# Kernel optimization log

Measured on AMD Instinct MI355X. Metric: run time of the kernel, lower is better.

Reference implementation:

```python
import math
import jax
import jax.numpy as jnp
from jax import lax
import numpy as np

D_MODEL = 1024
BATCH = 2
SEQ = 8192
DEPTH = 1
DEC_BATCH = 32
DEC_SEQ = 8
PAST_LEN = 8192

ATT_GROUPS = ((128, 1), (512, 4), (2048, 16))
N_GROUPS = 3
ATT_HEADS = 4
ATT_DH = 128
ATT_W = ATT_HEADS * ATT_DH
Q_ATT = N_GROUPS * ATT_W
BAND_BLK = 128
REL_BUCKETS = 32
REL_MAX_DIST = 2048
HG_HEADS = 4
HG_DK = 128
HG_DV = 128
HG_W = HG_HEADS * HG_DK
HG_VW = HG_HEADS * HG_DV
HG_CHUNK = 64
MEM_TOKENS = 256
MEM_HEADS = 4
MEM_DH = 128
MEM_W = MEM_HEADS * MEM_DH
D_FF = 4 * D_MODEL
CONV_W = 3
NORM_EPS = 1e-6
NEG_INF = -1e30
IN_SPLITS = (Q_ATT, Q_ATT, Q_ATT, HG_W, HG_W, HG_VW, HG_VW, MEM_W, D_MODEL, D_MODEL, D_MODEL)
IN_COLS = 3 * Q_ATT + 2 * HG_W + 2 * HG_VW + MEM_W + 3 * D_MODEL


def rms_norm(x, gain):
    xf = x.astype(jnp.float32)
    y = xf * lax.rsqrt(jnp.mean(xf * xf, axis=-1, keepdims=True) + NORM_EPS)
    return (y * gain.astype(jnp.float32)).astype(x.dtype)


def rel_bucket(dist):
    max_exact = REL_BUCKETS // 2
    d = jnp.maximum(dist, 1).astype(jnp.float32)
    large = max_exact + (jnp.log(d / max_exact) / math.log(REL_MAX_DIST / max_exact)
                         * (REL_BUCKETS - max_exact)).astype(jnp.int32)
    large = jnp.minimum(large, REL_BUCKETS - 1)
    return jnp.where(dist < max_exact, dist, large)


def group_lag_bias(rel_bias, g):
    window, dil = ATT_GROUPS[g]
    dist = jnp.arange(window // dil + 1, dtype=jnp.int32) * dil
    table = rel_bias[rel_bucket(dist)].astype(jnp.float32)
    return table[:, g * ATT_HEADS:(g + 1) * ATT_HEADS].T


def masked_softmax_parts(logits, valid):
    logits = jnp.where(valid, logits, NEG_INF)
    m = jnp.max(logits, axis=-1, keepdims=True)
    p = jnp.exp(logits - m)
    s = jnp.sum(p, axis=-1, keepdims=True)
    return p / s, s, m


def dilated_group_prompt(q, k, v, bias_lag, window, dil):
    B, S, H, Dh = q.shape
    n_lags = window // dil
    span = dil * BAND_BLK
    s_pad = -(-S // span) * span
    L = s_pad // dil
    nb = L // BAND_BLK

    def to_blocks(t):
        t = jnp.pad(t.astype(jnp.float32), ((0, 0), (0, s_pad - S), (0, 0), (0, 0)))
        t = t.reshape(B, L, dil, H, Dh).transpose(0, 2, 3, 1, 4)
        return t.reshape(B, dil, H, nb, BAND_BLK, Dh)

    def with_prev(t):
        prev = jnp.pad(t, ((0, 0), (0, 0), (0, 0), (1, 0), (0, 0), (0, 0)))[:, :, :, :-1]
        return jnp.concatenate([prev, t], axis=4)

    qb = to_blocks(q)
    kb = with_prev(to_blocks(k))
    vb = with_prev(to_blocks(v))
    qi = jnp.arange(BAND_BLK)[:, None]
    kj = jnp.arange(2 * BAND_BLK)[None, :]
    lag = BAND_BLK + qi - kj
    in_band = (lag >= 0) & (lag <= n_lags)
    blk = jnp.arange(nb)[:, None, None]
    valid = in_band[None] & ((blk > 0) | (kj >= BAND_BLK)[None])
    bias = bias_lag[:, jnp.clip(lag, 0, n_lags)]
    logits = (jnp.einsum('brhnqd,brhnkd->brhnqk', qb, kb) / math.sqrt(Dh)
              + bias[None, None, :, None])
    p, s, m = masked_softmax_parts(logits, valid[None, None, None])
    o = jnp.einsum('brhnqk,brhnkd->brhnqd', p, vb)
    lse = (m + jnp.log(s))[..., 0]
    o = o.reshape(B, dil, H, L, Dh).transpose(0, 3, 1, 2, 4).reshape(B, s_pad, H, Dh)[:, :S]
    lse = lse.reshape(B, dil, H, L).transpose(0, 3, 1, 2).reshape(B, s_pad, H)[:, :S]
    return o, lse


def dilated_group_sample(q, k_ctx, v_ctx, bias_lag, window, dil, n_past):
    T, Dh = q.shape[1], q.shape[3]
    n_lags = window // dil
    idx = n_past + jnp.arange(T)[:, None] - dil * jnp.arange(n_lags + 1)[None, :]
    valid = idx >= 0
    idx = jnp.maximum(idx, 0)
    kg = k_ctx.astype(jnp.float32)[:, idx]
    vg = v_ctx.astype(jnp.float32)[:, idx]
    logits = (jnp.einsum('bthd,btjhd->bhtj', q.astype(jnp.float32), kg) / math.sqrt(Dh)
              + bias_lag[:, None, :])
    p, s, m = masked_softmax_parts(logits, valid[None, None])
    o = jnp.einsum('bhtj,btjhd->bthd', p, vg)
    lse = (m + jnp.log(s))[..., 0].transpose(0, 2, 1)
    return o, lse


def dilated_attention(q, k, v, bias_lags, win_bufs):
    outs, lses, new_bufs = [], [], []
    for g, (window, dil) in enumerate(ATT_GROUPS):
        qg, kg, vg = q[:, :, g], k[:, :, g], v[:, :, g]
        if win_bufs is None:
            o, lse = dilated_group_prompt(qg, kg, vg, bias_lags[g], window, dil)
            kv = jnp.stack([kg, vg], axis=2)[:, -min(window, qg.shape[1]):]
        else:
            buf = win_bufs[g]
            n_past = buf.shape[1]
            k_ctx = jnp.concatenate([buf[:, :, 0].astype(kg.dtype), kg], axis=1)
            v_ctx = jnp.concatenate([buf[:, :, 1].astype(vg.dtype), vg], axis=1)
            o, lse = dilated_group_sample(qg, k_ctx, v_ctx, bias_lags[g], window, dil, n_past)
            kv = jnp.stack([k_ctx, v_ctx], axis=2)[:, -n_past:]
        outs.append(o)
        lses.append(lse)
        new_bufs.append(kv)
    w = jax.nn.softmax(jnp.stack(lses), axis=0)
    o = jnp.einsum('gbth,gbthd->bthd', w, jnp.stack(outs))
    return o, new_bufs


def hgrn2_recurrence(q, f_logit, i, lb, state0):
    f32 = jnp.float32
    B, T, H, Dk = q.shape
    Dv = i.shape[-1]
    f = lb + (1.0 - lb) * jax.nn.sigmoid(f_logit.astype(f32))
    g = jnp.log(f)
    k = 1.0 - f
    C = min(HG_CHUNK, T)
    t_pad = -(-T // C) * C
    n = t_pad // C

    def chunks(t):
        t = jnp.pad(t.astype(f32), ((0, 0), (0, t_pad - T), (0, 0), (0, 0)))
        return t.reshape(B, n, C, H, t.shape[-1]).transpose(1, 0, 3, 2, 4)

    causal = (jnp.arange(C)[:, None] >= jnp.arange(C)[None, :])[:, :, None]

    def step(S, inp):
        qc, gc, kc, vc = inp
        G = jnp.cumsum(gc, axis=2)
        o_inter = jnp.einsum('bhtk,bhkv->bhtv', qc * jnp.exp(G), S)
        diff = G[:, :, :, None, :] - G[:, :, None, :, :]
        decay = jnp.where(causal, jnp.exp(jnp.minimum(diff, 0.0)), 0.0)
        scores = jnp.einsum('bhtk,bhsk,bhtsk->bhts', qc, kc, decay)
        o_intra = jnp.einsum('bhts,bhsv->bhtv', scores, vc)
        G_end = G[:, :, -1:, :]
        S_new = (jnp.exp(G_end[:, :, 0, :, None]) * S
                 + jnp.einsum('bhsk,bhsv->bhkv', kc * jnp.exp(G_end - G), vc))
        return S_new, o_inter + o_intra

    S_fin, o = lax.scan(step, state0.astype(f32), (chunks(q), chunks(g), chunks(k), chunks(i)))
    o = o.transpose(1, 0, 3, 2, 4).reshape(B, t_pad, H, Dv)[:, :T]
    return o, S_fin


def memory_attention(q, mem_k, mem_v):
    logits = jnp.einsum('bthd,bmhd->bhtm', q.astype(jnp.float32), mem_k.astype(jnp.float32)) / math.sqrt(MEM_DH)
    p = jax.nn.softmax(logits, axis=-1)
    return jnp.einsum('bhtm,bmhd->bthd', p, mem_v.astype(jnp.float32))


def memory_kv(mem, gain, w_kv):
    B, M, _ = mem.shape
    return (rms_norm(mem, gain) @ w_kv).reshape(B, M, 2, MEM_HEADS, MEM_DH)


def token_mixer(h, win_bufs, hg_state0, mem_k, mem_v, bias_lags, lb,
                w_in, b_in, hg_norm, w_br_att, w_br_hg, w_br_mem, w_out):
    B, T, _ = h.shape
    dt = h.dtype
    offsets = np.cumsum(IN_SPLITS)[:-1].tolist()
    proj = h @ w_in + b_in
    q_a, k_a, v_a, hq, hf, hi, hgate, mq, ga, gh, gm = jnp.split(proj, offsets, axis=-1)
    att_shape = (B, T, N_GROUPS, ATT_HEADS, ATT_DH)
    att_o, new_win = dilated_attention(q_a.reshape(att_shape), k_a.reshape(att_shape),
                                       v_a.reshape(att_shape), bias_lags, win_bufs)
    hg_o, hg_state = hgrn2_recurrence(hq.reshape(B, T, HG_HEADS, HG_DK), hf.reshape(B, T, HG_HEADS, HG_DK),
                                      hi.reshape(B, T, HG_HEADS, HG_DV), lb.reshape(HG_HEADS, HG_DK), hg_state0)
    hg_o = rms_norm(hg_o, hg_norm) * jax.nn.sigmoid(hgate.reshape(B, T, HG_HEADS, HG_DV).astype(jnp.float32))
    mem_o = memory_attention(mq.reshape(B, T, MEM_HEADS, MEM_DH), mem_k, mem_v)
    merged = (jax.nn.sigmoid(ga) * (att_o.reshape(B, T, ATT_W).astype(dt) @ w_br_att)
              + jax.nn.sigmoid(gh) * (hg_o.reshape(B, T, HG_VW).astype(dt) @ w_br_hg)
              + jax.nn.sigmoid(gm) * (mem_o.reshape(B, T, MEM_W).astype(dt) @ w_br_mem))
    return merged @ w_out, new_win, hg_state


def conv_ffn(h, conv_buf, w_a, w_b, conv_w, conv_b, w_d):
    T = h.shape[1]
    a = h @ w_a
    ctx = jnp.concatenate([conv_buf.astype(a.dtype), a], axis=1)
    c = conv_b
    for j in range(CONV_W):
        c = c + ctx[:, j:j + T] * conv_w[j]
    y = (jax.nn.silu(c) * (h @ w_b)) @ w_d
    return y, ctx[:, -(CONV_W - 1):]


def decoder_layer(x, win_bufs, hg_state0, conv_buf0, mem_k, mem_v, bias_lags, lb,
                  norm_mix_pre, norm_mix_post, w_in, b_in, hg_norm, w_br_att, w_br_hg, w_br_mem, w_out,
                  norm_ffn_pre, norm_ffn_post, w_ffn_a, w_ffn_b, ffn_conv_w, ffn_conv_b, w_ffn_d):
    mix, new_win, hg_state = token_mixer(rms_norm(x, norm_mix_pre), win_bufs, hg_state0, mem_k, mem_v,
                                         bias_lags, lb, w_in, b_in, hg_norm, w_br_att, w_br_hg, w_br_mem, w_out)
    x = x + rms_norm(mix, norm_mix_post)
    f, conv_buf = conv_ffn(rms_norm(x, norm_ffn_pre), conv_buf0, w_ffn_a, w_ffn_b, ffn_conv_w, ffn_conv_b, w_ffn_d)
    x = x + rms_norm(f, norm_ffn_post)
    return x, new_win, hg_state, conv_buf


def setup_inputs(seed: int = 0) -> dict:
    key = jax.random.key(seed)
    keys = iter(jax.random.split(key, 40))

    def nrm(shape, scale=1.0):
        return jax.random.normal(next(keys), shape, jnp.float32) * scale

    def gain(shape):
        return 1.0 + nrm(shape, 0.05)

    win_lens = [min(w, PAST_LEN) for w, _ in ATT_GROUPS]
    return {
        'x_prompt': nrm((BATCH, SEQ, D_MODEL)),
        'x_sample': nrm((DEC_BATCH, DEC_SEQ, D_MODEL)),
        'mem_prompt': nrm((BATCH, MEM_TOKENS, D_MODEL)),
        'cache_win1_kv': nrm((DEPTH, DEC_BATCH, win_lens[0], 2, ATT_HEADS, ATT_DH)),
        'cache_win2_kv': nrm((DEPTH, DEC_BATCH, win_lens[1], 2, ATT_HEADS, ATT_DH)),
        'cache_win3_kv': nrm((DEPTH, DEC_BATCH, win_lens[2], 2, ATT_HEADS, ATT_DH)),
        'cache_mem_kv': nrm((DEPTH, DEC_BATCH, MEM_TOKENS, 2, MEM_HEADS, MEM_DH)),
        'state_hgrn': nrm((DEPTH, DEC_BATCH, HG_HEADS, HG_DK, HG_DV), 0.5),
        'state_ffn_conv': nrm((DEPTH, DEC_BATCH, CONV_W - 1, D_FF)),
        'rel_bias': nrm((REL_BUCKETS, N_GROUPS * ATT_HEADS), 0.5),
# ... rest of the reference not shown
```

## Files before the change

### kernel.hip

```cpp
#include <hip/hip_runtime.h>
#include <cstdio>
#include <cstdint>

#ifndef PROBE_SEL
#define PROBE_SEL 63
#endif
#ifndef PROBE_REPEAT
#define PROBE_REPEAT (-1)
#endif
#ifndef MIX1_SEL
#define MIX1_SEL 63
#endif
#ifndef MK_ONE_LAUNCH
#define MK_ONE_LAUNCH 1
#endif

namespace {
typedef unsigned short bf16_t;
typedef short bf16x8 __attribute__((ext_vector_type(8)));
typedef float f32x4 __attribute__((ext_vector_type(4)));
typedef float f32x2 __attribute__((ext_vector_type(2)));
typedef unsigned u32x4 __attribute__((ext_vector_type(4)));
typedef unsigned u32x2 __attribute__((ext_vector_type(2)));

// ... 614 lines not shown
    float* qs = ks + 1024;
    float* is_ = qs + 1024;
    float* part = is_ + 1024;
    float* osq = part + 512;
    const int tid = threadIdx.x, lane = tid & 63, wave = tid >> 6;
    const bf16_t* PROJ = (const bf16_t*)(P.ws + WS_PROJ); const float* LB = (const float*)(P.ws + WS_TAB) + 3 * 4 * 132;
    __syncthreads();
    for (int idx = tid; idx < 1024; idx += NTHR) { const int t = idx >> 7, k = idx & 127; const bf16_t* pr = PROJ + (size_t)(MP + sb * 8 + t) * NIN + h * 128 + k;
        const float lb = LB[h * 128 + k]; const float f = lb + (1.0f - lb) * sigmoidf_(bf2f(pr[C_HF]));
        fs[idx] = f; ks[idx] = 1.0f - f; qs[idx] = bf2f(pr[C_HQ]); is_[idx] = bf2f(pr[C_HI]); }
    const int v = tid & 127, kq = tid >> 7;
    const float* s_in = P.in[7] + ((size_t)(sb * 4 + h) * 128) * 128; float* s_out = P.out + O_SHG + ((size_t)(sb * 4 + h) * 128) * 128;
    float S[32];
#pragma unroll
    for (int i = 0; i < 32; ++i) S[i] = s_in[(size_t)(kq * 32 + i) * 128 + v];
    __syncthreads();
    const float gain = P.in[15][v];
    for (int t = 0; t < 8; ++t) {
        const float iv = is_[t * 128 + v]; float po = 0.f;
#pragma unroll
        for (int i = 0; i < 32; ++i) { const int k = kq * 32 + i; S[i] = fs[t * 128 + k] * S[i] + ks[t * 128 + k] * iv; po += S[i] * qs[t * 128 + k]; }
        part[kq * 128 + v] = po;
        __syncthreads();
        if (tid < 128) { const float o = (part[v] + part[128 + v]) + (part[256 + v] + part[384 + v]);
            const float ss = wave_sum(o * o); if (lane == 0) osq[wave] = ss;
            part[v] = o; }
        __syncthreads();
        if (tid < 128) { const float o = part[v]; const float r = rsqrtf((osq[0] + osq[1]) * (1.0f / 128.0f) + EPS);
            const size_t row = (size_t)(MP + sb * 8 + t); const float gate = sigmoidf_(bf2f(PROJ[row * NIN + C_HG + h * 128 + v]));
            ((bf16_t*)(P.ws + WS_ABR))[((size_t)1 * MT + row) * 512 + h * 128 + v] = (bf16_t)f2bf(o * r * gain * gate); }
        __syncthreads();
    }
#pragma unroll
    for (int i = 0; i < 32; ++i) s_out[(size_t)(kq * 32 + i) * 128 + v] = S[i];
}

constexpr int HL_QS = 136, HL_VS = 144;
constexpr int HL_KI = 64 * HL_QS * 2, HL_KT = HL_KI + 160 * HL_QS * 2, HL_VV = HL_KT + 64 * HL_VS * 2, HL_TT = HL_VV + 64 * HL_VS * 2;
typedef __attribute__((address_space(3))) v4i16_t* lds_v4p;
__device__ __forceinline__ bf16x8 tr_pair(unsigned a_lo, unsigned a_hi) {
    const v4i16_t lo = __builtin_amdgcn_ds_read_tr16_b64_v4i16((lds_v4p)(uintptr_t)a_lo), hi = __builtin_amdgcn_ds_read_tr16_b64_v4i16((lds_v4p)(uintptr_t)a_hi);
    return (bf16x8){lo[0], lo[1], lo[2], lo[3], hi[0], hi[1], hi[2], hi[3]};
}
__device__ __forceinline__ void hgrn_local_unit(const Params& P, int bh, int c, unsigned char* lds) {
    bf16_t* QI = (bf16_t*)lds; bf16_t* KI = (bf16_t*)(lds + HL_KI); bf16_t* KT = (bf16_t*)(lds + HL_KT); bf16_t* VV = (bf16_t*)(lds + HL_VV); float* TT = (float*)(lds + HL_TT);
    const int tid = threadIdx.x, lane = tid & 63, wave = tid >> 6, fr = lane & 15, fq = lane >> 4;
    const int b = bh >> 2, h = bh & 3; const size_t row0 = (size_t)b * SEQ + (size_t)c * 64;
    const bf16_t* PROJ = (const bf16_t*)(P.ws + WS_PROJ); const float* LB = (const float*)(P.ws + WS_TAB) + 3 * 4 * 132;
    __syncthreads();
    {
#pragma unroll
        for (int it = 0; it < 2; ++it) { const int idx = tid + NTHR * it, sr = idx >> 4, ch = idx & 15;
            *(u32x4*)(VV + sr * HL_VS + ch * 8) = *(const u32x4*)(PROJ + (row0 + sr) * NIN + C_HI + h * 128 + ch * 8); }
    }
    const int k = tid & 127, I = tid >> 7;
    float Gl[16], qv[16], kk[16];
    {
        const bf16_t* pr = PROJ + (row0 + 16 * I) * NIN + h * 128 + k; const float lb = LB[h * 128 + k]; float run = 0.f;
#pragma unroll
        for (int j = 0; j < 16; ++j) { const float x = bf2f(pr[(size_t)j * NIN + C_HF]); const float f = lb + (1.0f - lb) * sigmoidf_(x); run += __logf(f); Gl[j] = run; kk[j] = 1.0f - f; qv[j] = bf2f(pr[(size_t)j * NIN + C_HQ]); }
        TT[I * 128 + k] = run;
    }
    __syncthreads();
    {
        const float T0 = TT[k], T1 = TT[128 + k], T2 = TT[256 + k], T3 = TT[384 + k];
        const float rI = I == 0 ? 0.f : (I == 1 ? T0 : (I == 2 ? T0 + T1 : T0 + T1 + T2));
        const float TI = I == 0 ? T0 : (I == 1 ? T1 : (I == 2 ? T2 : T3));
        const float gend = (T0 + T1) + (T2 + T3);
        const float eR = __expf(rI);
        const float Tn1 = I == 0 ? T1 : (I == 1 ? T2 : T3), Tn2 = I == 0 ? T2 : T3;
        const float f2 = __expf(Tn1), f3 = __expf(Tn1 + Tn2);
        const float fT = __expf(gend - (rI + TI));
        const int ibase0 = 0, ibase1 = 16, ibase2 = 48, ibase3 = 96;
        const int dbase = I == 0 ? ibase0 : (I == 1 ? ibase1 : (I == 2 ? ibase2 : ibase3));
        bf16_t* HQT = (bf16_t*)(P.ws + WS_HQT) + (row0 + 16 * I) * 512 + h * 128 + k;
#pragma unroll
        for (int j = 0; j < 16; ++j) {
            const int t = 16 * I + j;
            const float qi = qv[j] * __expf(Gl[j]);
            QI[t * HL_QS + k] = (bf16_t)f2bf(qi); HQT[(size_t)j * 512] = (bf16_t)f2bf(qi * eR);
            KI[(dbase + t) * HL_QS + k] = (bf16_t)f2bf(kk[j] * __expf(-Gl[j]));
            const float kh = kk[j] * __expf(TI - Gl[j]);
            if (I == 0) { KI[(ibase1 + t) * HL_QS + k] = (bf16_t)f2bf(kh); KI[(ibase2 + t) * HL_QS + k] = (bf16_t)f2bf(kh * f2); KI[(ibase3 + t) * HL_QS + k] = (bf16_t)f2bf(kh * f3); }
            else if (I == 1) { KI[(ibase2 + t) * HL_QS + k] = (bf16_t)f2bf(kh); KI[(ibase3 + t) * HL_QS + k] = (bf16_t)f2bf(kh * f2); }
            else if (I == 2) { KI[(ibase3 + t) * HL_QS + k] = (bf16_t)f2bf(kh); }
            KT[t * HL_VS + k] = (bf16_t)f2bf(kh * fT);
        }
        if (I == 3) ((float*)(P.ws + WS_DC))[((size_t)bh * 128 + c) * 128 + k] = __expf(gend);
    }
    __syncthreads();
    const unsigned lbase = (unsigned)(uintptr_t)lds;
    const unsigned trow = (unsigned)(4 * fq + ((lane >> 2) & 3)), tcol = (unsigned)((lane & 3) * 8);
    {
        const int I2 = wave >> 1, vh = wave & 1;
        const int ib = I2 == 0 ? 0 : (I2 == 1 ? 16 : (I2 == 2 ? 48 : 96));
        f32x4 sT[4];
#pragma unroll
        for (int J = 0; J < 4; ++J) { sT[J] = (f32x4){0.f, 0.f, 0.f, 0.f};
            if (J <= I2) {
#pragma unroll
                for (int q4 = 0; q4 < 4; ++q4) { const bf16x8 a = *(const bf16x8*)(KI + (ib + 16 * J + fr) * HL_QS + q4 * 32 + fq * 8); const bf16x8 bb = *(const bf16x8*)(QI + (16 * I2 + fr) * HL_QS + q4 * 32 + fq * 8);
                    sT[J] = __builtin_amdgcn_mfma_f32_16x16x32_bf16(a, bb, sT[J], 0, 0, 0); }
                if (J == I2) {
#pragma unroll
                    for (int r = 0; r < 4; ++r) if (4 * fq + r > fr) sT[J][r] = 0.f; }
            } }
        u32x4 p0, p1; p0.x = pk2(sT[0][0], sT[0][1]); p0.y = pk2(sT[0][2], sT[0][3]); p0.z = pk2(sT[1][0], sT[1][1]); p0.w = pk2(sT[1][2], sT[1][3]);
        p1.x = pk2(sT[2][0], sT[2][1]); p1.y = pk2(sT[2][2], sT[2][3]); p1.z = pk2(sT[3][0], sT[3][1]); p1.w = pk2(sT[3][2], sT[3][3]);
        const bf16x8 pa0 = __builtin_bit_cast(bf16x8, p0), pa1 = __builtin_bit_cast(bf16x8, p1);
        float* OI = (float*)(P.ws + WS_OINTRA) + (row0 + 16 * I2 + 4 * fq) * 512 + h * 128 + fr;
#pragma unroll
        for (int vb = 0; vb < 4; ++vb) { const int vblk = vh * 4 + vb;
            const unsigned va = lbase + HL_VV + trow * (HL_VS * 2) + tcol + vblk * 32;
            f32x4 o = (f32x4){0.f, 0.f, 0.f, 0.f};
            o = __builtin_amdgcn_mfma_f32_16x16x32_bf16(pa0, tr_pair(va, va + 16 * (HL_VS * 2)), o, 0, 0, 0);
            if (I2 >= 2) o = __builtin_amdgcn_mfma_f32_16x16x32_bf16(pa1, tr_pair(va + 32 * (HL_VS * 2), va + 48 * (HL_VS * 2)), o, 0, 0, 0);
#pragma unroll
            for (int r = 0; r < 4; ++r) OI[(size_t)r * 512 + vblk * 16] = o[r]; }
    }
    {
        float* Up = (float*)(P.ws + WS_U) + ((size_t)bh * 128 + c) * 16384 + (16 * wave + 4 * fq) * 128 + fr;
        const unsigned ka = lbase + HL_KT + trow * (HL_VS * 2) + tcol + wave * 32;
        const bf16x8 a0 = tr_pair(ka, ka + 16 * (HL_VS * 2)), a1 = tr_pair(ka + 32 * (HL_VS * 2), ka + 48 * (HL_VS * 2));
#pragma unroll
        for (int vblk = 0; vblk < 8; ++vblk) { const unsigned va = lbase + HL_VV + trow * (HL_VS * 2) + tcol + vblk * 32;
            f32x4 u = (f32x4){0.f, 0.f, 0.f, 0.f};
            u = __builtin_amdgcn_mfma_f32_16x16x32_bf16(a0, tr_pair(va, va + 16 * (HL_VS * 2)), u, 0, 0, 0);
            u = __builtin_amdgcn_mfma_f32_16x16x32_bf16(a1, tr_pair(va + 32 * (HL_VS * 2), va + 48 * (HL_VS * 2)), u, 0, 0, 0);
#pragma unroll
            for (int r = 0; r < 4; ++r) Up[(size_t)r * 128 + vblk * 16] = u[r]; }
    }
}

template <int SEL> __device__ __forceinline__ void phase_mix1(const Params& P, unsigned char* lds) {
    unsigned char* ws = P.ws; bf16_t* PROJ = (bf16_t*)(ws + WS_PROJ);
    const float* BT = (const float*)(ws + WS_TAB);
    constexpr int N_DIL = 3 * 2 * 4 * 64, N_MEM = 2 * 4 * 64, N_HL = 8 * 128, N_SA = 32 * 3 * 4, N_SM = 32 * 4, N_SH = 32 * 4;
    constexpr int NTOT = N_HL + N_SA + N_SM + N_SH;
    if (SEL & 1) attn_units(P, lds);
    for (int it = blockIdx.x; it < NTOT; it += gridDim.x) {
        int r = it;
        if (r < N_HL) { if (SEL & 4) hgrn_local_unit(P, r >> 7, r & 127, lds); continue; }
        r -= N_HL;
        if (r < N_SA + N_SM) {
            int sb, g, h;
            if (r < N_SA) { sb = r / 12; g = (r / 4) % 3; h = r & 3; } else { const int q = r - N_SA; sb = q >> 2; g = 3; h = q & 3; }
            const int W = g == 0 ? 128 : (g == 1 ? 512 : (g == 2 ? 2048 : 256)), dil = g == 0 ? 1 : (g == 1 ? 4 : (g == 2 ? 16 : -1));
            const float* cache = (g == 0 ? P.in[3] : (g == 1 ? P.in[4] : (g == 2 ? P.in[5] : P.in[6]))) + (size_t)sb * W * 1024 + h * 128;
            const float* neu = P.out + (g == 0 ? O_SW1 : (g == 1 ? O_SW2 : O_SW3)) + ((size_t)sb * W + (W - 8)) * 1024 + h * 128;
            const long row0 = MP + sb * 8;
            const int tq = g < 3 ? 1 : 0, base_idx = g < 3 ? W : 0;
            auto kp = [&](int t, int j) { const int idx = base_idx + tq * t - dil * j; return idx < W ? cache + (size_t)idx * 1024 : neu + (size_t)(idx - W) * 1024; };
            bf16_t* op = g < 3 ? (bf16_t*)(ws + WS_ATTO) + ((long)g * MT + row0) * 512 + h * 128 : (bf16_t*)(ws + WS_ABR) + ((long)2 * MT + row0) * 512 + h * 128;
            if (SEL & 8) sample_attn_item(PROJ + row0 * NIN + (g < 3 ? C_Q + g * 512 : C_MQ) + h * 128, g < 3 ? 129 : 256, g < 3 ? BT + (g * 4 + h) * 132 : nullptr,
                kp, op, 512, g < 3 ? (float*)(ws + WS_LSE) + ((long)g * MT + row0) * 4 + h : nullptr, 4, lds);
            continue; }
        r -= N_SA;
        r -= N_SM;
        if (SEL & 32) sample_hgrn_item(P, r >> 2, r & 3, lds);
    }
}

__device__ __forceinline__ void phase_scan(const Params& P) {
    const float* __restrict__ U = (const float*)(P.ws + WS_U); const float* __restrict__ DC = (const float*)(P.ws + WS_DC); bf16_t* __restrict__ S0 = (bf16_t*)(P.ws + WS_S0);
    for (int e = blockIdx.x * NTHR + threadIdx.x; e < 8 * 16384; e += gridDim.x * NTHR) {
        const int bh = e >> 14, kv = e & 16383, k = kv >> 7; float S = 0.f;
        const float* up = U + (size_t)bh * 128 * 16384 + kv; const float* dp = DC + (size_t)bh * 128 * 128 + k; bf16_t* sp = S0 + (size_t)bh * 128 * 16384 + kv;
        for (int c0 = 0; c0 < 128; c0 += 16) {
            float u[16], d[16];
#pragma unroll
            for (int i = 0; i < 16; ++i) { u[i] = up[(size_t)(c0 + i) * 16384]; d[i] = dp[(c0 + i) * 128]; }
#pragma unroll
            for (int i = 0; i < 16; ++i) { sp[(size_t)(c0 + i) * 16384] = (bf16_t)f2bf(S); S = d[i] * S + u[i]; }
        }
        P.out[O_PHG + (size_t)bh * 16384 + kv] = S;
    }
}

constexpr int HF_SS = 144, HF_QS = 136, HF_QT = 128 * HF_SS * 2, HF_SSQ = HF_QT + 64 * HF_QS * 2;
__device__ __forceinline__ void hgrn_final_unit(const Params& P, int bh, int c, unsigned char* lds) {
    bf16_t* Ss = (bf16_t*)lds; bf16_t* Qt = (bf16_t*)(lds + HF_QT); float* ssq = (float*)(lds + HF_SSQ);
    const int tid = threadIdx.x, lane = tid & 63, wave = tid >> 6, fr = lane & 15, fq = lane >> 4;
    const int b = bh >> 2, h = bh & 3; const size_t row0 = (size_t)b * SEQ + (size_t)c * 64;
    __syncthreads();
    { const bf16_t* s0 = (const bf16_t*)(P.ws + WS_S0) + ((size_t)bh * 128 + c) * 16384;
#pragma unroll
      for (int it = 0; it < 4; ++it) { const int idx = tid + NTHR * it, kr = idx >> 4, ch = idx & 15; *(u32x4*)(Ss + kr * HF_SS + ch * 8) = *(const u32x4*)(s0 + kr * 128 + ch * 8); }
      const bf16_t* HQT = (const bf16_t*)(P.ws + WS_HQT);
#pragma unroll
      for (int it = 0; it < 2; ++it) { const int idx = tid + NTHR * it, tr = idx >> 4, ch = idx & 15; *(u32x4*)(Qt + tr * HF_QS + ch * 8) = *(const u32x4*)(HQT + (row0 + tr) * 512 + h * 128 + ch * 8); } }
    __syncthreads();
    const int I = wave & 3, vh = wave >> 2;
    const unsigned lbase = (unsigned)(uintptr_t)lds;
    const unsigned trow = (unsigned)(4 * fq + ((lane >> 2) & 3)), tcol = (unsigned)((lane & 3) * 8);
    bf16x8 af[4];
#pragma unroll
    for (int kk = 0; kk < 4; ++kk) { const u32x2 lo = *(const u32x2*)(Qt + (16 * I + fr) * HF_QS + kk * 32 + 4 * fq), hi = *(const u32x2*)(Qt + (16 * I + fr) * HF_QS + kk * 32 + 16 + 4 * fq);
        u32x4 w; w.x = lo.x; w.y = lo.y; w.z = hi.x; w.w = hi.y; af[kk] = __builtin_bit_cast(bf16x8, w); }
    const size_t rowb = row0 + 16 * I + 4 * fq;
    f32x4 o[4]; float part[4] = {0.f, 0.f, 0.f, 0.f};
#pragma unroll
    for (int vb = 0; vb < 4; ++vb) { const int vblk = vh * 4 + vb;
        const float* oi = (const float*)(P.ws + WS_OINTRA) + rowb * 512 + h * 128 + vblk * 16 + fr;
        o[vb] = (f32x4){oi[0], oi[512], oi[1024], oi[1536]};
#pragma unroll
        for (int kk = 0; kk < 4; ++kk) { const unsigned sa = lbase + (trow + 32 * kk) * (HF_SS * 2) + tcol + vblk * 32;
            o[vb] = __builtin_amdgcn_mfma_f32_16x16x32_bf16(af[kk], tr_pair(sa, sa + 16 * (HF_SS * 2)), o[vb], 0, 0, 0); }
#pragma unroll
        for (int r = 0; r < 4; ++r) part[r] += o[vb][r] * o[vb][r]; }
#pragma unroll
    for (int r = 0; r < 4; ++r) { part[r] += __shfl_xor(part[r], 1); part[r] += __shfl_xor(part[r], 2); part[r] += __shfl_xor(part[r], 4); part[r] += __shfl_xor(part[r], 8);
        if (fr == 0) ssq[vh * 64 + 16 * I + 4 * fq + r] = part[r]; }
    __syncthreads();
    const float* gain = P.in[15];
#pragma unroll
    for (int r = 0; r < 4; ++r) { const int t = 16 * I + 4 * fq + r; const float rs = rsqrtf((ssq[t] + ssq[64 + t]) * (1.0f / 128.0f) + EPS);
        const size_t row = row0 + t; const bf16_t* gp = (const bf16_t*)(P.ws + WS_PROJ) + row * NIN + C_HG + h * 128 + fr; bf16_t* op = (bf16_t*)(P.ws + WS_ABR) + ((size_t)1 * MT + row) * 512 + h * 128 + fr;
#pragma unroll
        for (int vb = 0; vb < 4; ++vb) { const int v = (vh * 4 + vb) * 16; op[v] = (bf16_t)f2bf(o[vb][r] * rs * gain[v + fr] * sigmoidf_(bf2f(gp[v]))); } }
}
__device__ __forceinline__ void phase_mix2(const Params& P, unsigned char* lds) {
    for (int it = blockIdx.x; it < 1024; it += gridDim.x) hgrn_final_unit(P, it >> 7, it & 127, lds);
    const int lane = threadIdx.x & 63, wave = threadIdx.x >> 6; const int gw = blockIdx.x * NWAVES + wave, NGW = gridDim.x * NWAVES;
    const bf16_t* ATTO = (const bf16_t*)(P.ws + WS_ATTO); const float* LSE = (const float*)(P.ws + WS_LSE); bf16_t* ABR = (bf16_t*)(P.ws + WS_ABR);
    for (int row = gw; row < MT; row += NGW) {
        const int h = lane >> 4; const float l0 = LSE[((size_t)0 * MT + row) * 4 + h], l1 = LSE[((size_t)1 * MT + row) * 4 + h], l2 = LSE[((size_t)2 * MT + row) * 4 + h];
        const float m = fmaxf(l0, fmaxf(l1, l2)); float w0 = __expf(l0 - m), w1 = __expf(l1 - m), w2 = __expf(l2 - m); const float inv = 1.0f / (w0 + w1 + w2); w0 *= inv; w1 *= inv; w2 *= inv;
        float a[8], b2[8], c2[8], o[8];
        load_bf16x8(ATTO + ((size_t)0 * MT + row) * 512 + lane * 8, a); load_bf16x8(ATTO + ((size_t)1 * MT + row) * 512 + lane * 8, b2); load_bf16x8(ATTO + ((size_t)2 * MT + row) * 512 + lane * 8, c2);
#pragma unroll
        for (int e = 0; e < 8; ++e) o[e] = w0 * a[e] + w1 * b2[e] + w2 * c2[e];
        store_bf16x8(ABR + (size_t)row * 512 + lane * 8, o);
    }
}

struct BranchOrder {
    pg8::StaticOrder so;
    __device__ __forceinline__ bool next(int i, pg8::Unit& u) const { pg8::Unit t; if (!so.next(i / 3, t)) return false; const int br = i % 3; u.pm = br * (MT / 256) + t.pm; u.pn = br * 4 + t.pn; return true; }
    __device__ __forceinline__ void a_ready(const pg8::Unit&) const {}
    __device__ __forceinline__ void done(const pg8::Unit&) const {}
};
struct EpiBranch {
    static constexpr bool PERM = true, AFTER_DRAIN = false; const bf16_t* PROJ; bf16_t* MERGED;
    __device__ __forceinline__ bool keep(const pg8::Unit& u) const { return (u.pn >> 2) < 2; }
    __device__ __forceinline__ void operator()(f32x4 (&acc)[2][2][4][2], const pg8::Unit& u, int wr, int wc, int fr, int fq) const {
        const int br = u.pn >> 2, pn = u.pn & 3, pm = u.pm - br * (MT / 256);
        const int row0 = pm * 256 + wr * 64 + fr, col0 = pn * 256 + wc * 32 + 8 * fq;
        const int gc = br == 0 ? C_GA : (br == 1 ? C_GH : C_GM), gn = br == 0 ? C_GH : C_GM;
#pragma unroll
        for (int ai = 0; ai < 2; ++ai)
#pragma unroll
            for (int m = 0; m < 4; ++m)
#pragma unroll
                for (int bj = 0; bj < 2; ++bj) {
                    const int row = row0 + ai * 128 + m * 16, col = col0 + bj * 128; const bf16_t* pr = PROJ + (size_t)row * NIN + col;
                    float gcur[8], fac[8]; load_bf16x8(pr + gc, gcur);
                    if (br < 2) { float gnx[8]; load_bf16x8(pr + gn, gnx);
#pragma unroll
                        for (int e = 0; e < 8; ++e) fac[e] = (1.0f + __expf(-gnx[e])) / (1.0f + __expf(-gcur[e])); }
                    else {
#pragma unroll
                        for (int e = 0; e < 8; ++e) fac[e] = 1.0f / (1.0f + __expf(-gcur[e])); }
#pragma unroll
                    for (int e = 0; e < 4; ++e) { acc[ai][bj][m][0][e] *= fac[e]; acc[ai][bj][m][1][e] *= fac[4 + e]; }
                    if (br == 2) { const f32x4 a = acc[ai][bj][m][0], b = acc[ai][bj][m][1]; float v[8] = {a[0], a[1], a[2], a[3], b[0], b[1], b[2], b[3]}; store_bf16x8(MERGED + (size_t)row * 1024 + col, v); }
                }
    }
};
__device__ __forceinline__ void phase_branch(const Params& P, unsigned char* lds) {
    float* red = (float*)lds; unsigned char* ws = P.ws;
    const bf16_t* ABR = (const bf16_t*)(ws + WS_ABR); const bf16_t* WBR = (const bf16_t*)(ws + WS_WBR_T); const bf16_t* PROJ = (const bf16_t*)(ws + WS_PROJ); bf16_t* MERGED = (bf16_t*)(ws + WS_MERGED);
    {
        pg8::Gemm g{ABR, WBR, 3 * MT, 3 * 1024, 512}; BranchOrder S; S.so.init(MP, 1024, (int)gridDim.x, (int)blockIdx.x);
        const EpiBranch E{PROJ, MERGED};
        pg8::gemm_phase<EpiBranch, BranchOrder, false, true>((PG8_LAS unsigned char*)lds, g, S, E);
    }
    constexpr int NU = 4 * 16;
    for (int u = blockIdx.x; u < NU; u += gridDim.x) {
        const int tr = 256 + (u & 3), tc = u >> 2;
        float msum[8] = {0.f, 0.f, 0.f, 0.f, 0.f, 0.f, 0.f, 0.f};
#pragma unroll
        for (int br = 0; br < 3; ++br) {
            sgemm_unit(ABR + (size_t)br * MT * 512, 512, WBR + (size_t)br * 1024 * 512, 512, 512, tr * 64, tc * 64, red, [&](int row, int col, float* v) {
                float g[8]; load_bf16x8(PROJ + (size_t)row * NIN + (br == 0 ? C_GA : (br == 1 ? C_GH : C_GM)) + col, g);
#pragma unroll
                for (int e = 0; e < 8; ++e) msum[e] += sigmoidf_(g[e]) * v[e];
                if (br == 2) store_bf16x8(MERGED + (size_t)row * 1024 + col, msum); });
        }
    }
}
struct StoreF32x4 { float* C; __device__ __forceinline__ void operator()(int row, int col, const f32x4& v) const { *(f32x4*)(C + (size_t)row * 1024 + col) = v; } };
struct StoreBf16x8 { bf16_t* C; int ldc; __device__ __forceinline__ void operator()(int row, int col, float* v) const { store_bf16x8(C + (size_t)row * ldc + col, v); } };
__device__ __forceinline__ void phase_gemm_f32(const bf16_t* A, const bf16_t* Bt, int K, float* C, unsigned char* lds) {
    float* red = (float*)lds;
    {
        pg8::Gemm g{A, Bt, MP, 1024, K}; pg8::StaticOrder S; S.init(MP, 1024, (int)gridDim.x, (int)blockIdx.x);
        const pg8::Epi4<StoreF32x4> E{StoreF32x4{C}};
        pg8::gemm_phase<pg8::Epi4<StoreF32x4>, pg8::StaticOrder, false, true>((PG8_LAS unsigned char*)lds, g, S, E);
    }
    constexpr int NU = 4 * 16;
    for (int u = blockIdx.x; u < NU; u += gridDim.x) { const int tr = 256 + (u & 3), tc = u >> 2;
        sgemm_unit(A, K, Bt, K, K, tr * 64, tc * 64, red, [&](int row, int col, float* v) { store_f32x8(C + (size_t)row * 1024 + col, v); }); }
}
__device__ __forceinline__ void phase_ffn_up(const Params& P, unsigned char* lds) {
    float* red = (float*)lds; const bf16_t* XN = (const bf16_t*)(P.ws + WS_XN); const bf16_t* W = (const bf16_t*)(P.ws + WS_WAB_T); bf16_t* AB = (bf16_t*)(P.ws + WS_AB);
    const StoreBf16x8 f{AB, 8192};
    {
        pg8::Gemm g{XN, W, MP, 8192, D}; pg8::StaticOrder S; S.init(MP, 8192, (int)gridDim.x, (int)blockIdx.x);
        const pg8::Epi8<StoreBf16x8> E{f};
        pg8::gemm_phase<pg8::Epi8<StoreBf16x8>, pg8::StaticOrder, true, true>((PG8_LAS unsigned char*)lds, g, S, E);
    }
    constexpr int NU = 4 * 128;
    for (int u = blockIdx.x; u < NU; u += gridDim.x) { const int tr = 256 + (u & 3), tc = u >> 2; sgemm_unit(XN, D, W, D, D, tr * 64, tc * 64, red, f); }
}
__device__ __forceinline__ void phase_mid_norm(const Params& P) {
    const int lane = threadIdx.x & 63, wave = threadIdx.x >> 6; const int gw = blockIdx.x * NWAVES + wave, NGW = gridDim.x * NWAVES;
    const float* MIX = (const float*)(P.ws + WS_MIX); bf16_t* XN = (bf16_t*)(P.ws + WS_XN);
    for (int row = gw; row < MT; row += NGW) {
        const float* xr = row < MP ? P.in[0] + (size_t)row * D : P.in[1] + (size_t)(row - MP) * D; float* yr = P.out + (size_t)row * D;
        f32x4 m[4], x[4]; float s = 0.f;
#pragma unroll
        for (int j = 0; j < 4; ++j) { m[j] = ((const f32x4*)(MIX + (size_t)row * D))[lane + 64 * j]; s += (m[j].x * m[j].x + m[j].y * m[j].y) + (m[j].z * m[j].z + m[j].w * m[j].w); }
        const float r = rsqrtf(wave_sum(s) * (1.0f / 1024.0f) + EPS); float s2 = 0.f;
#pragma unroll
        for (int j = 0; j < 4; ++j) { const f32x4 g = ((const f32x4*)P.in[12])[lane + 64 * j]; x[j] = ((const f32x4*)xr)[lane + 64 * j] + m[j] * r * g; ((f32x4*)yr)[lane + 64 * j] = x[j];
            s2 += (x[j].x * x[j].x + x[j].y * x[j].y) + (x[j].z * x[j].z + x[j].w * x[j].w); }
        const float r2 = rsqrtf(wave_sum(s2) * (1.0f / 1024.0f) + EPS);
#pragma unroll
        for (int j = 0; j < 4; ++j) { const f32x4 g = ((const f32x4*)P.in[22])[lane + 64 * j]; u32x2 o; o.x = pk2(x[j].x * r2 * g.x, x[j].y * r2 * g.y); o.y = pk2(x[j].z * r2 * g.z, x[j].w * r2 * g.w);
            ((u32x2*)(XN + (size_t)row * D))[lane + 64 * j] = o; }
    }
}
__device__ __forceinline__ void phase_ffn_gate(const Params& P) {
    const bf16_t* AB = (const bf16_t*)(P.ws + WS_AB); bf16_t* H = (bf16_t*)(P.ws + WS_H);
    const float* cw = P.in[26]; const float* cb = P.in[27]; const float* cbuf = P.in[8];
    for (size_t idx = (size_t)blockIdx.x * NTHR + threadIdx.x; idx < (size_t)MT * 512; idx += (size_t)gridDim.x * NTHR) {
        const int row = (int)(idx >> 9), n = (int)(idx & 511) * 8; const int cofs = (n >> 7) * 256 + (n & 127);
        float a[8], b[8], a1[8], a2[8];
        load_bf16x8(AB + (size_t)row * 8192 + cofs, a); load_bf16x8(AB + (size_t)row * 8192 + cofs + 128, b);
        if (row < MP) { const int t = row & 8191;
            if (t >= 1) load_bf16x8(AB + (size_t)(row - 1) * 8192 + cofs, a1); else { for (int e = 0; e < 8; ++e) a1[e] = 0.f; }
            if (t >= 2) load_bf16x8(AB + (size_t)(row - 2) * 8192 + cofs, a2); else { for (int e = 0; e < 8; ++e) a2[e] = 0.f; }
            if (t >= SEQ - 2) store_f32x8(P.out + O_PCONV + ((size_t)(row >> 13) * 2 + (t - (SEQ - 2))) * DFF + n, a);
        } else { const int sb = (row - MP) >> 3, st = (row - MP) & 7; const float* cbb = cbuf + (size_t)sb * 2 * DFF + n;
            if (st >= 1) load_bf16x8(AB + (size_t)(row - 1) * 8192 + cofs, a1); else { for (int e = 0; e < 8; ++e) a1[e] = cbb[DFF + e]; }
            if (st >= 2) load_bf16x8(AB + (size_t)(row - 2) * 8192 + cofs, a2); else { for (int e = 0; e < 8; ++e) a2[e] = cbb[(st == 0 ? 0 : DFF) + e]; }
            if (st >= 6) store_f32x8(P.out + O_SCONV + ((size_t)sb * 2 + (st - 6)) * DFF + n, a);
        }
        float o[8];
#pragma unroll
        for (int e = 0; e < 8; ++e) { const float c = cb[n + e] + a2[e] * cw[n + e] + a1[e] * cw[DFF + n + e] + a[e] * cw[2 * DFF + n + e]; o[e] = c * sigmoidf_(c) * b[e]; }
        store_bf16x8(H + (size_t)row * DFF + n, o);
    }
}
__device__ __forceinline__ void phase_final_norm(const Params& P) {
    const int lane = threadIdx.x & 63, wave = threadIdx.x >> 6; const int gw = blockIdx.x * NWAVES + wave, NGW = gridDim.x * NWAVES;
    const float* Fm = (const float*)(P.ws + WS_MIX);
    for (int row = gw; row < MT; row += NGW) {
        float* yr = P.out + (size_t)row * D; f32x4 m[4]; float s = 0.f;
#pragma unroll
        for (int j = 0; j < 4; ++j) { m[j] = ((const f32x4*)(Fm + (size_t)row * D))[lane + 64 * j]; s += (m[j].x * m[j].x + m[j].y * m[j].y) + (m[j].z * m[j].z + m[j].w * m[j].w); }
        const float r = rsqrtf(wave_sum(s) * (1.0f / 1024.0f) + EPS);
#pragma unroll
        for (int j = 0; j < 4; ++j) { const f32x4 g = ((const f32x4*)P.in[23])[lane + 64 * j]; ((f32x4*)yr)[lane + 64 * j] = ((const f32x4*)yr)[lane + 64 * j] + m[j] * r * g; }
    }
}

constexpr int NPHASE = 12;
__global__ void __launch_bounds__(NTHR, 2) mega_fwd(Params P) {
    extern __shared__ __attribute__((aligned(16))) unsigned char lds[];
    volatile unsigned* MISC = (volatile unsigned*)(lds + LDS_BYTES - 64);
    if (threadIdx.x < 16) MISC[threadIdx.x] = 0u;
    __syncthreads();
    XcdBarrier bar; bar.bar = (unsigned*)(P.ws + WS_CTL) + 4096; bar.x = 0; bar.st = nullptr;
    const bool multi = (P.ph_hi - P.ph_lo) > 1;
    if (multi) bar = xcd_barrier_post((unsigned*)(P.ws + WS_CTL) + 4096, MISC);
    const int lo = P.ph_lo, hi = P.ph_hi;
#ifndef ONLY_PHASE
#define ONLY_PHASE (-1)
#endif
#define IN(k) (lo <= (k) && (k) < hi && (ONLY_PHASE < 0 || ONLY_PHASE == (k)))
#define SEAM(k) do { if (IN(k) && IN((k) + 1)) xcd_barrier(bar); } while (0)
    if (IN(0)) phase_prep(P, lds);
#if PROBE_REPEAT == 0
    xcd_barrier(bar); phase_prep(P, lds);
#endif
    SEAM(0);
    if (IN(1)) phase_inproj(P, lds);
    SEAM(1);
    if (IN(2)) phase_mix1<63>(P, lds);
#if PROBE_REPEAT == 2
    xcd_barrier(bar); phase_mix1<PROBE_SEL>(P, lds);
#endif
    SEAM(2);
    if (IN(3)) phase_scan(P);
#if PROBE_REPEAT == 3
    xcd_barrier(bar); phase_scan(P);
#endif
    SEAM(3);
    if (IN(4)) phase_mix2(P, lds);
#if PROBE_REPEAT == 4
    xcd_barrier(bar); phase_mix2(P, lds);
#endif
    SEAM(4);
    if (IN(5)) phase_branch(P, lds);
    SEAM(5);
    if (IN(6)) phase_gemm_f32((const bf16_t*)(P.ws + WS_MERGED), (const bf16_t*)(P.ws + WS_WOUT_T), 1024, (float*)(P.ws + WS_MIX), lds);
    SEAM(6);
    if (IN(7)) phase_mid_norm(P);
    SEAM(7);
    if (IN(8)) phase_ffn_up(P, lds);
    SEAM(8);
    if (IN(9)) phase_ffn_gate(P);
#if PROBE_REPEAT == 9
    xcd_barrier(bar); phase_ffn_gate(P);
#endif
    SEAM(9);
    if (IN(10)) phase_gemm_f32((const bf16_t*)(P.ws + WS_H), (const bf16_t*)(P.ws + WS_WD_T), 4096, (float*)(P.ws + WS_MIX), lds);
    SEAM(10);
    if (IN(11)) phase_final_norm(P);
#undef IN
#undef SEAM
}
}

extern "C" void kernel_launch(void* const* d_in, const int* in_sizes, int n_in, void* d_out, int out_size, void* d_ws, size_t ws_size, hipStream_t stream) {
    static int ready = 0;
    if (ready == 0) {
        if (n_in != 29 || (size_t)out_size != O_END || ws_size < WS_END) { fprintf(stderr, "kernel_launch: unexpected shapes (n_in %d out %d ws %zu)\n", n_in, out_size, ws_size); ready = -1; return; }
        if (hipFuncSetAttribute((const void*)mega_fwd, hipFuncAttributeMaxDynamicSharedMemorySize, LDS_BYTES) != hipSuccess) { fprintf(stderr, "kernel_launch: hipFuncSetAttribute failed\n"); ready = -1; return; }
        ready = 1;
    }
    if (ready < 0) return;
    (void)hipMemsetAsync((char*)d_ws + WS_CTL, 0, CTL_BYTES, stream);
    Params p{};
    for (int i = 0; i < 29; ++i) p.in[i] = (const float*)d_in[i];
    p.out = (float*)d_out; p.ws = (unsigned char*)d_ws;
#if MK_ONE_LAUNCH
    p.ph_lo = 0; p.ph_hi = NPHASE;
    hipLaunchKernelGGL(mega_fwd, dim3(256), dim3(NTHR), LDS_BYTES, stream, p);
#else
    for (int ph = 0; ph < NPHASE; ++ph) { p.ph_lo = ph; p.ph_hi = ph + 1; hipLaunchKernelGGL(mega_fwd, dim3(256), dim3(NTHR), LDS_BYTES, stream, p); }
#endif
}
```

Baseline: 1.878 ms.

## Fuse FFN causal conv and SiLU gating into the up-projection GEMM epilogue

The FFN up-projection GEMM epilogue now applies the depthwise conv3, SiLU and gate multiply directly from accumulators, writing H instead of the 8192-wide AB intermediate. Neighbouring rows are fetched with DPP lane moves, and tile-boundary halo rows are shared through LDS. Those halos come from a small pre-GEMM recompute of the previous rows and from per-tile exchange, with a fixed block-to-tile order. The sample rows get their own fused split-K unit. This removes the AB round trip through memory and one grid-wide barrier phase, at the cost of extra halo recompute, intra-block barriers inside the epilogue, and a rigid grid-size assumption (blockIdx maps to 8 tiles each).

```diff
diff --git a/kernel.hip b/kernel.hip
--- a/kernel.hip
+++ b/kernel.hip
@@ -940,16 +940,137 @@
     for (int u = blockIdx.x; u < NU; u += gridDim.x) { const int tr = 256 + (u & 3), tc = u >> 2;
         sgemm_unit(A, K, Bt, K, K, tr * 64, tc * 64, red, [&](int row, int col, float* v) { store_f32x8(C + (size_t)row * 1024 + col, v); }); }
 }
+constexpr int HB_OFF = 131072;
+struct FfnOrder {
+    int c;
+    __device__ __forceinline__ bool next(int i, pg8::Unit& u) const { if (i >= 8) return false; u.pn = c & 31; u.pm = 8 * (c >> 5) + i; return true; }
+    __device__ __forceinline__ void a_ready(const pg8::Unit&) const {}
+    __device__ __forceinline__ void done(const pg8::Unit&) const {}
+};
+#define DPP_MOV(oldv, srcv, ctrl, bc) __builtin_bit_cast(float, __builtin_amdgcn_update_dpp(__builtin_bit_cast(int, (float)(oldv)), __builtin_bit_cast(int, (float)(srcv)), (ctrl), 0xf, 0xf, (bc)))
+struct EpiFfn {
+    static constexpr bool PERM = true, AFTER_DRAIN = false;
+    bf16_t* H; const float* cw; const float* cb; float* pconv; float* hb;
+    __device__ __forceinline__ bool keep(const pg8::Unit&) const { return false; }
+    __device__ __forceinline__ void operator()(f32x4 (&acc)[2][2][4][2], const pg8::Unit& u, int wr, int wc, int fr, int fq) const {
+        const int par = u.pm & 1, lc = wc * 32 + 8 * fq, n0 = u.pn * 128 + lc;
+        if (fr >= 14) {
+#pragma unroll
+            for (int ai = 0; ai < 2; ++ai) { const int bnd = 2 * ai + wr;
+                float* dst = hb + ((bnd < 3 ? (par * 4 + bnd + 1) : ((par ^ 1) * 4)) * 2 + (fr - 14)) * 128 + lc;
+                *(f32x4*)dst = acc[ai][0][3][0]; *(f32x4*)(dst + 4) = acc[ai][0][3][1]; }
+            if ((u.pm & 31) == 31 && wr == 1) { float* pc = pconv + ((size_t)(u.pm >> 5) * 2 + (fr - 14)) * DFF + n0; *(f32x4*)pc = acc[1][0][3][0]; *(f32x4*)(pc + 4) = acc[1][0][3][1]; }
+        }
+        asm volatile("s_waitcnt lgkmcnt(0)" ::: "memory"); __builtin_amdgcn_s_barrier(); asm volatile("" ::: "memory");
+        float w0[8], w1[8], w2[8], cbv[8];
+#pragma unroll
+        for (int e = 0; e < 8; e += 4) { const f32x4 a = *(const f32x4*)(cw + n0 + e), b = *(const f32x4*)(cw + DFF + n0 + e), c = *(const f32x4*)(cw + 2 * DFF + n0 + e), d = *(const f32x4*)(cb + n0 + e);
+#pragma unroll
+            for (int i = 0; i < 4; ++i) { w0[e + i] = a[i]; w1[e + i] = b[i]; w2[e + i] = c[i]; cbv[e + i] = d[i]; } }
+#pragma unroll
+        for (int ai = 0; ai < 2; ++ai) { const int bnd = 2 * ai + wr;
+            const float* hp = hb + ((par * 4 + bnd) * 2) * 128 + lc;
+            float prev[8];
+            { const f32x4 h2a = *(const f32x4*)hp, h2b = *(const f32x4*)(hp + 4), h1a = *(const f32x4*)(hp + 128), h1b = *(const f32x4*)(hp + 132);
+#pragma unroll
+              for (int i = 0; i < 4; ++i) { prev[i] = fr == 15 ? h1a[i] : h2a[i]; prev[4 + i] = fr == 15 ? h1b[i] : h2b[i]; } }
+#pragma unroll
+            for (int m = 0; m < 4; ++m) {
+                float hv[8];
+#pragma unroll
+                for (int e = 0; e < 8; ++e) { const float cur = acc[ai][0][m][e >> 2][e & 3];
+                    const float x1 = DPP_MOV(0.f, prev[e], 0x10F, true);
+                    const float p1 = DPP_MOV(x1, cur, 0x111, false);
+                    const float x2 = DPP_MOV(0.f, prev[e], 0x10E, true);
+                    const float p2 = DPP_MOV(x2, cur, 0x112, false);
+                    const float c = cbv[e] + w0[e] * p2 + w1[e] * p1 + w2[e] * cur;
+                    hv[e] = c / (1.0f + __expf(-c)) * acc[ai][1][m][e >> 2][e & 3]; prev[e] = cur; }
+                store_bf16x8(H + (size_t)(u.pm * 256 + ai * 128 + wr * 64 + m * 16 + fr) * DFF + n0, hv);
+            } }
+    }
+};
+__device__ __forceinline__ void sample_ffn_unit(const Params& P, int tr, int tc, float* red) {
+    const bf16_t* __restrict__ A = (const bf16_t*)(P.ws + WS_XN); const bf16_t* __restrict__ Bt = (const bf16_t*)(P.ws + WS_WAB_T);
+    const int tid = threadIdx.x, lane = tid & 63, wave = tid >> 6, kq = wave >> 1, ch = wave & 1, fr = lane & 15, fq = lane >> 4;
+    const int row0 = MP + tr * 64, n0 = tc * 32, brow = (n0 >> 7) * 256 + (n0 & 127);
+    f32x4 acc[4][2];
+#pragma unroll
+    for (int i = 0; i < 4; ++i)
+#pragma unroll
+        for (int j = 0; j < 2; ++j) acc[i][j] = (f32x4){0.f, 0.f, 0.f, 0.f};
+    const bf16_t* ap = A + (size_t)(row0 + fr) * D + fq * 8 + kq * 256;
+    const bf16_t* bp = Bt + (size_t)(brow + ch * 128 + fr) * D + fq * 8 + kq * 256;
+#pragma unroll 4
+    for (int k = 0; k < 256; k += 32) {
+        bf16x8 a[4], b[2];
+#pragma unroll
+        for (int i = 0; i < 4; ++i) a[i] = *(const bf16x8*)(ap + (size_t)i * 16 * D + k);
+#pragma unroll
+        for (int j = 0; j < 2; ++j) b[j] = *(const bf16x8*)(bp + (size_t)j * 16 * D + k);
+#pragma unroll
+        for (int i = 0; i < 4; ++i)
+#pragma unroll
+            for (int j = 0; j < 2; ++j) acc[i][j] = __builtin_amdgcn_mfma_f32_16x16x32_bf16(a[i], b[j], acc[i][j], 0, 0, 0);
+    }
+    __syncthreads();
+#pragma unroll
+    for (int i = 0; i < 4; ++i)
+#pragma unroll
+        for (int j = 0; j < 2; ++j)
+#pragma unroll
+            for (int r = 0; r < 4; ++r) red[(kq * 64 + i * 16 + 4 * fq + r) * 65 + ch * 32 + j * 16 + fr] = acc[i][j][r];
+    __syncthreads();
+    const int row = tid >> 3, lc = (tid & 7) * 4, st = row & 7, sb = (tr * 64 + row) >> 3;
+    const float* cw = P.in[26]; const float* cbias = P.in[27]; const float* cbuf = P.in[8] + (size_t)sb * 2 * DFF + n0 + lc;
+    float o[4];
+#pragma unroll
+    for (int e = 0; e < 4; ++e) {
+        auto rsum = [&](int rr, int cc) { return (red[(0 * 64 + rr) * 65 + cc] + red[(1 * 64 + rr) * 65 + cc]) + (red[(2 * 64 + rr) * 65 + cc] + red[(3 * 64 + rr) * 65 + cc]); };
+        const float a0 = rsum(row, lc + e), b0 = rsum(row, 32 + lc + e);
+        const float a1 = st >= 1 ? rsum(row - (st >= 1 ? 1 : 0), lc + e) : cbuf[DFF + e];
+        const float a2 = st >= 2 ? rsum(row - (st >= 2 ? 2 : 0), lc + e) : (st == 1 ? cbuf[DFF + e] : cbuf[e]);
+        const int n = n0 + lc + e;
+        const float c = cbias[n] + a2 * cw[n] + a1 * cw[DFF + n] + a0 * cw[2 * DFF + n];
+        o[e] = c / (1.0f + __expf(-c)) * b0;
+        if (st >= 6) P.out[O_SCONV + ((size_t)sb * 2 + (st - 6)) * DFF + n] = a0;
+    }
+    u32x2 w; w.x = pk2(o[0], o[1]); w.y = pk2(o[2], o[3]);
+    *(u32x2*)((bf16_t*)(P.ws + WS_H) + (size_t)(row0 + row) * DFF + n0 + lc) = w;
+}
 __device__ __forceinline__ void phase_ffn_up(const Params& P, unsigned char* lds) {
-    float* red = (float*)lds; const bf16_t* XN = (const bf16_t*)(P.ws + WS_XN); const bf16_t* W = (const bf16_t*)(P.ws + WS_WAB_T); bf16_t* AB = (bf16_t*)(P.ws + WS_AB);
-    const StoreBf16x8 f{AB, 8192};
-    {
-        pg8::Gemm g{XN, W, MP, 8192, D}; pg8::StaticOrder S; S.init(MP, 8192, (int)gridDim.x, (int)blockIdx.x);
-        const pg8::Epi8<StoreBf16x8> E{f};
-        pg8::gemm_phase<pg8::Epi8<StoreBf16x8>, pg8::StaticOrder, true, true>((PG8_LAS unsigned char*)lds, g, S, E);
-    }
-    constexpr int NU = 4 * 128;
-    for (int u = blockIdx.x; u < NU; u += gridDim.x) { const int tr = 256 + (u & 3), tc = u >> 2; sgemm_unit(XN, D, W, D, D, tr * 64, tc * 64, red, f); }
+    float* red = (float*)lds; const bf16_t* XN = (const bf16_t*)(P.ws + WS_XN); const bf16_t* W = (const bf16_t*)(P.ws + WS_WAB_T);
+    float* hb = (float*)(lds + HB_OFF);
+    const int tid = threadIdx.x, lane = tid & 63, wave = tid >> 6, fr = lane & 15, fq = lane >> 4;
+    const int c = (int)blockIdx.x, pn = c & 31, pm0 = 8 * (c >> 5);
+    {
+        __syncthreads();
+        if ((pm0 & 31) != 0) {
+            f32x4 acc[8];
+#pragma unroll
+            for (int j = 0; j < 8; ++j) acc[j] = (f32x4){0.f, 0.f, 0.f, 0.f};
+            const bf16_t* ap = XN + (size_t)(pm0 * 256 - 16 + fr) * D + wave * 128 + fq * 8;
+            const bf16_t* bp = W + (size_t)(pn * 256 + fr) * D + wave * 128 + fq * 8;
+#pragma unroll
+            for (int k = 0; k < 128; k += 32) { const bf16x8 a = *(const bf16x8*)(ap + k);
+#pragma unroll
+                for (int j = 0; j < 8; ++j) { const bf16x8 b = *(const bf16x8*)(bp + (size_t)j * 16 * D + k); acc[j] = __builtin_amdgcn_mfma_f32_16x16x32_bf16(a, b, acc[j], 0, 0, 0); } }
+            if (fq == 3) {
+#pragma unroll
+                for (int j = 0; j < 8; ++j) { red[(wave * 2 + 0) * 128 + j * 16 + fr] = acc[j][2]; red[(wave * 2 + 1) * 128 + j * 16 + fr] = acc[j][3]; } }
+            __syncthreads();
+            if (tid < 256) { const int rr = tid >> 7, cc = tid & 127; float sum = 0.f;
+#pragma unroll
+                for (int w = 0; w < 8; ++w) sum += red[(w * 2 + rr) * 128 + cc];
+                hb[rr * 128 + cc] = sum; }
+        } else { if (tid < 256) hb[tid] = 0.f; }
+        __syncthreads();
+    }
+    {
+        pg8::Gemm g{XN, W, MP, 8192, D}; FfnOrder S{c};
+        const EpiFfn E{(bf16_t*)(P.ws + WS_H), P.in[26], P.in[27], P.out + O_PCONV, hb};
+        pg8::gemm_phase<EpiFfn, FfnOrder, true, true>((PG8_LAS unsigned char*)lds, g, S, E);
+    }
+    for (int u = blockIdx.x; u < 4 * 128; u += gridDim.x) sample_ffn_unit(P, u & 3, u >> 2, red);
 }
 __device__ __forceinline__ void phase_mid_norm(const Params& P) {
     const int lane = threadIdx.x & 63, wave = threadIdx.x >> 6; const int gw = blockIdx.x * NWAVES + wave, NGW = gridDim.x * NWAVES;
@@ -967,28 +1088,6 @@
 #pragma unroll
         for (int j = 0; j < 4; ++j) { const f32x4 g = ((const f32x4*)P.in[22])[lane + 64 * j]; u32x2 o; o.x = pk2(x[j].x * r2 * g.x, x[j].y * r2 * g.y); o.y = pk2(x[j].z * r2 * g.z, x[j].w * r2 * g.w);
             ((u32x2*)(XN + (size_t)row * D))[lane + 64 * j] = o; }
-    }
-}
-__device__ __forceinline__ void phase_ffn_gate(const Params& P) {
-    const bf16_t* AB = (const bf16_t*)(P.ws + WS_AB); bf16_t* H = (bf16_t*)(P.ws + WS_H);
-    const float* cw = P.in[26]; const float* cb = P.in[27]; const float* cbuf = P.in[8];
-    for (size_t idx = (size_t)blockIdx.x * NTHR + threadIdx.x; idx < (size_t)MT * 512; idx += (size_t)gridDim.x * NTHR) {
-        const int row = (int)(idx >> 9), n = (int)(idx & 511) * 8; const int cofs = (n >> 7) * 256 + (n & 127);
-        float a[8], b[8], a1[8], a2[8];
-        load_bf16x8(AB + (size_t)row * 8192 + cofs, a); load_bf16x8(AB + (size_t)row * 8192 + cofs + 128, b);
-        if (row < MP) { const int t = row & 8191;
-            if (t >= 1) load_bf16x8(AB + (size_t)(row - 1) * 8192 + cofs, a1); else { for (int e = 0; e < 8; ++e) a1[e] = 0.f; }
-            if (t >= 2) load_bf16x8(AB + (size_t)(row - 2) * 8192 + cofs, a2); else { for (int e = 0; e < 8; ++e) a2[e] = 0.f; }
-            if (t >= SEQ - 2) store_f32x8(P.out + O_PCONV + ((size_t)(row >> 13) * 2 + (t - (SEQ - 2))) * DFF + n, a);
-        } else { const int sb = (row - MP) >> 3, st = (row - MP) & 7; const float* cbb = cbuf + (size_t)sb * 2 * DFF + n;
-            if (st >= 1) load_bf16x8(AB + (size_t)(row - 1) * 8192 + cofs, a1); else { for (int e = 0; e < 8; ++e) a1[e] = cbb[DFF + e]; }
-            if (st >= 2) load_bf16x8(AB + (size_t)(row - 2) * 8192 + cofs, a2); else { for (int e = 0; e < 8; ++e) a2[e] = cbb[(st == 0 ? 0 : DFF) + e]; }
-            if (st >= 6) store_f32x8(P.out + O_SCONV + ((size_t)sb * 2 + (st - 6)) * DFF + n, a);
-        }
-        float o[8];
-#pragma unroll
-        for (int e = 0; e < 8; ++e) { const float c = cb[n + e] + a2[e] * cw[n + e] + a1[e] * cw[DFF + n + e] + a[e] * cw[2 * DFF + n + e]; o[e] = c * sigmoidf_(c) * b[e]; }
-        store_bf16x8(H + (size_t)row * DFF + n, o);
     }
 }
 __device__ __forceinline__ void phase_final_norm(const Params& P) {
@@ -1048,12 +1147,7 @@
     if (IN(7)) phase_mid_norm(P);
     SEAM(7);
     if (IN(8)) phase_ffn_up(P, lds);
-    SEAM(8);
-    if (IN(9)) phase_ffn_gate(P);
-#if PROBE_REPEAT == 9
-    xcd_barrier(bar); phase_ffn_gate(P);
-#endif
-    SEAM(9);
+    if (IN(8) && IN(10)) xcd_barrier(bar);
     if (IN(10)) phase_gemm_f32((const bf16_t*)(P.ws + WS_H), (const bf16_t*)(P.ws + WS_WD_T), 4096, (float*)(P.ws + WS_MIX), lds);
     SEAM(10);
     if (IN(11)) phase_final_norm(P);
```

Result: faster. 1.671 ms (-11.0%).
